# Performance work log

Hardware: AMD Instinct MI355X
Metric: run time of the kernel (lower is better)

## Reference

```python
import math
import jax, jax.numpy as jnp
from jax import lax

D_MODEL = 1024
BATCH = 2
SEQ = 8192
DEPTH = 4

GRID_W = 64
CTX_LEN = 256
EPS = 1e-6

GDN_QK_HEADS = 8
GDN_V_HEADS = 16
GDN_HEAD_DIM = 128
GDN_QK_W = GDN_QK_HEADS * GDN_HEAD_DIM
GDN_V_W = GDN_V_HEADS * GDN_HEAD_DIM
GDN_QKV_W = 2 * GDN_QK_W + GDN_V_W
GDN_IN_W = GDN_QKV_W + GDN_V_W + 4 * GDN_V_HEADS
GDN_CHUNK = 64

LRU_W = D_MODEL
LRU_BLOCKS = 4
LRU_BS = LRU_W // LRU_BLOCKS
RG_C = 8.0

CONV_W = 4
CONV_LEFT = 2

N_GDN = (DEPTH + 1) // 2
N_LRU = DEPTH // 2


def rmsnorm(x, g):
    xf = x.astype(jnp.float32)
    y = xf * lax.rsqrt(jnp.mean(xf * xf, axis=-1, keepdims=True) + EPS)
    return y.astype(x.dtype) * g


def l2norm(x):
    xf = x.astype(jnp.float32)
    return (xf * lax.rsqrt(jnp.sum(xf * xf, axis=-1, keepdims=True) + EPS)).astype(x.dtype)


def short_conv(x, w):
    T = x.shape[1]
    xp = jnp.pad(x, ((0, 0), (CONV_LEFT, CONV_W - 1 - CONV_LEFT), (0, 0)))
    out = xp[:, 0:T] * w[0]
    for j in range(1, CONV_W):
        out = out + xp[:, j:j + T] * w[j]
    return out


def to_col_major(t, rows):
    B, T, D = t.shape
    return t.reshape(B, rows, GRID_W, D).transpose(0, 2, 1, 3).reshape(B, T, D)


def from_col_major(t, rows):
    B, T, D = t.shape
    return t.reshape(B, GRID_W, rows, D).transpose(0, 2, 1, 3).reshape(B, T, D)


def chunk_gated_delta(q, k, v, g, beta, s0):
    out_dtype = v.dtype
    q, k, v, g, beta = (t.astype(jnp.float32) for t in (q, k, v, g, beta))
    B, T, H, DK = q.shape
    DV = v.shape[-1]
    C = GDN_CHUNK
    N = T // C
    ch = lambda t: t.reshape(B, N, C, H, -1).transpose(0, 3, 1, 2, 4)
    q, k, v = ch(q), ch(k), ch(v)
    g = g.reshape(B, N, C, H).transpose(0, 3, 1, 2)
    beta = beta.reshape(B, N, C, H).transpose(0, 3, 1, 2)
    g = jnp.cumsum(g, axis=-1)
    tril = jnp.tril(jnp.ones((C, C), bool))
    strict = jnp.tril(jnp.ones((C, C), bool), -1)
    diff = g[..., :, None] - g[..., None, :]
    decay = jnp.where(tril, jnp.exp(jnp.where(tril, diff, 0.0)), 0.0)
    kb = k * beta[..., None]
    L = jnp.where(strict, jnp.einsum('bhncd,bhnsd->bhncs', kb, k) * decay, 0.0)
    eye = jnp.eye(C, dtype=jnp.float32)
    rhs = jnp.concatenate([v * beta[..., None], kb * jnp.exp(g)[..., None]], axis=-1)
    sol = lax.linalg.triangular_solve(eye + L, rhs, left_side=True, lower=True, unit_diagonal=True)
    u, w = sol[..., :DV], sol[..., DV:]
    qk = jnp.where(tril, jnp.einsum('bhncd,bhnsd->bhncs', q, k) * decay, 0.0)
    q_dec = q * jnp.exp(g)[..., None]
    k_dec = k * jnp.exp(g[..., -1:] - g)[..., None]
    g_last = jnp.exp(g[..., -1])

    def step(S, xs):
        qk_i, u_i, w_i, qd_i, kd_i, gl_i = xs
        v_new = u_i - jnp.einsum('bhcd,bhde->bhce', w_i, S)
        o = jnp.einsum('bhcd,bhde->bhce', qd_i, S) + jnp.einsum('bhcs,bhse->bhce', qk_i, v_new)
        S = S * gl_i[..., None, None] + jnp.einsum('bhcd,bhce->bhde', kd_i, v_new)
        return S, o

    xs = tuple(jnp.moveaxis(t, 2, 0) for t in (qk, u, w, q_dec, k_dec, g_last))
    S, o = lax.scan(step, s0.astype(jnp.float32), xs)
    o = o.transpose(1, 0, 3, 2, 4).reshape(B, T, H, DV)
    return o.astype(out_dtype), S


def gdn_sequence(h, w_in, conv_w, a_log, dt_bias, norm_g, w_out, s0):
    B, T, _ = h.shape
    proj = h @ w_in
    qkv, z, ab = jnp.split(proj, [GDN_QKV_W, GDN_QKV_W + GDN_V_W], axis=-1)
    qkv = jax.nn.silu(short_conv(qkv, conv_w))
    q, k, v = jnp.split(qkv, [GDN_QK_W, 2 * GDN_QK_W], axis=-1)
    rep = GDN_V_HEADS // GDN_QK_HEADS
    q = jnp.repeat(l2norm(q.reshape(B, T, GDN_QK_HEADS, GDN_HEAD_DIM)) * (GDN_HEAD_DIM ** -0.5), rep, axis=2)
    k = jnp.repeat(l2norm(k.reshape(B, T, GDN_QK_HEADS, GDN_HEAD_DIM)), rep, axis=2)
    v = v.reshape(B, T, GDN_V_HEADS, GDN_HEAD_DIM)
    ab = ab.reshape(B, T, 2, 2, GDN_V_HEADS).astype(jnp.float32)
    g = -jnp.exp(a_log) * jax.nn.softplus(ab[..., 0, :] + dt_bias)
    beta = jax.nn.sigmoid(ab[..., 1, :])
    o_f, s_f = chunk_gated_delta(q, k, v, g[:, :, 0], beta[:, :, 0], s0[0])
    fl = lambda t: jnp.flip(t, axis=1)
    o_b, s_b = chunk_gated_delta(fl(q), fl(k), fl(v), fl(g[:, :, 1]), fl(beta[:, :, 1]), s0[1])
    o = o_f + fl(o_b)
    o = rmsnorm(o, norm_g) * jax.nn.silu(z).reshape(B, T, GDN_V_HEADS, GDN_HEAD_DIM)
    y = o.reshape(B, T, GDN_V_W) @ w_out
    return y, jnp.stack([s_f, s_b])


def gdn_mixer(h_ctx, h_lat, w_in, conv_w, a_log, dt_bias, norm_g, w_out):
    B = h_ctx.shape[0]
    s0 = jnp.zeros((2, B, GDN_V_HEADS, GDN_HEAD_DIM, GDN_HEAD_DIM), jnp.float32)
    y_ctx, s_ctx = gdn_sequence(h_ctx, w_in, conv_w, a_log, dt_bias, norm_g, w_out, s0)
    y_lat, _ = gdn_sequence(h_lat, w_in, conv_w, a_log, dt_bias, norm_g, w_out, s_ctx)
    return y_ctx, y_lat


def linear_scan(a, b, h0):
    def combine(l, r):
        return (l[0] * r[0], r[0] * l[1] + r[1])
    a_cum, h = lax.associative_scan(combine, (a, b), axis=1)
    return a_cum * h0[:, None] + h


def rglru_sequence(h, w_in, conv_w, conv_b, w_r, b_r, w_i, b_i, lam, w_out, h0):
    B, T, _ = h.shape
    xb, gate = jnp.split(h @ w_in, [LRU_W], axis=-1)
    xc = short_conv(xb, conv_w) + conv_b
    xblk = xc.reshape(B, T, LRU_BLOCKS, LRU_BS)
    r = jax.nn.sigmoid(jnp.einsum('btnc,dncs->btdns', xblk, w_r).reshape(B, T, 2, LRU_W) + b_r)
    i = jax.nn.sigmoid(jnp.einsum('btnc,dncs->btdns', xblk, w_i).reshape(B, T, 2, LRU_W) + b_i)
    log_a = -RG_C * r.astype(jnp.float32) * jax.nn.softplus(-lam.astype(jnp.float32))
    a = jnp.exp(log_a)
    b = jnp.sqrt(-jnp.expm1(2.0 * log_a)) * (i.astype(jnp.float32) * xc.astype(jnp.float32)[:, :, None])
    h_f = linear_scan(a[:, :, 0], b[:, :, 0], h0[0])
    h_b = jnp.flip(linear_scan(jnp.flip(a[:, :, 1], 1), jnp.flip(b[:, :, 1], 1), h0[1]), 1)
    y = ((h_f + h_b).astype(h.dtype) * jax.nn.silu(gate)) @ w_out
    return y, jnp.stack([h_f[:, -1], h_b[:, 0]])


def rglru_mixer(h_ctx, h_lat, w_in, conv_w, conv_b, w_r, b_r, w_i, b_i, lam, w_out):
    B = h_ctx.shape[0]
    h0 = jnp.zeros((2, B, LRU_W), jnp.float32)
    y_ctx, h_ctx_state = rglru_sequence(h_ctx, w_in, conv_w, conv_b, w_r, b_r, w_i, b_i, lam, w_out, h0)
    y_lat, _ = rglru_sequence(h_lat, w_in, conv_w, conv_b, w_r, b_r, w_i, b_i, lam, w_out, h_ctx_state)
    return y_ctx, y_lat


def setup_inputs(seed: int = 0) -> dict:
    key = jax.random.key(seed)
    ks = jax.random.split(key, 24)
    nrm = lambda k, shape, s: jax.random.normal(k, shape, jnp.float32) * s
    x = nrm(ks[0], (BATCH, SEQ, D_MODEL), 1.0)
    c = nrm(ks[1], (BATCH, D_MODEL), 1.0)
    ctx = nrm(ks[2], (BATCH, CTX_LEN, D_MODEL), 1.0)
    c_ctx = nrm(ks[3], (D_MODEL,), 1.0)
    mod_w = nrm(ks[4], (DEPTH, D_MODEL, 3 * D_MODEL), 0.5 * D_MODEL ** -0.5)
    mod_b = nrm(ks[5], (DEPTH, 3 * D_MODEL), 0.02)
    norm_g = 1.0 + nrm(ks[6], (DEPTH, D_MODEL), 0.02)
    gdn_w_in = nrm(ks[7], (N_GDN, D_MODEL, GDN_IN_W), D_MODEL ** -0.5)
    gdn_conv = nrm(ks[8], (N_GDN, CONV_W, GDN_QKV_W), CONV_W ** -0.5)
    gdn_a_log = jnp.log(jax.random.uniform(ks[9], (N_GDN, 2, GDN_V_HEADS), jnp.float32, 1.0, 16.0))
    dt = jnp.exp(jax.random.uniform(ks[10], (N_GDN, 2, GDN_V_HEADS), jnp.float32, math.log(1e-3), math.log(1e-1)))
    gdn_dt_bias = dt + jnp.log(-jnp.expm1(-dt))
    gdn_norm_g = 1.0 + nrm(ks[11], (N_GDN, GDN_HEAD_DIM), 0.02)
    gdn_w_out = nrm(ks[12], (N_GDN, GDN_V_W, D_MODEL), GDN_V_W ** -0.5)
    lru_w_in = nrm(ks[13], (N_LRU, D_MODEL, 2 * LRU_W), D_MODEL ** -0.5)
    lru_conv_w = nrm(ks[14], (N_LRU, CONV_W, LRU_W), CONV_W ** -0.5)
    lru_conv_b = nrm(ks[15], (N_LRU, LRU_W), 0.02)
    lru_w_r = nrm(ks[16], (N_LRU, 2, LRU_BLOCKS, LRU_BS, LRU_BS), LRU_BS ** -0.5)
    lru_b_r = nrm(ks[17], (N_LRU, 2, LRU_W), 0.02)
    lru_w_i = nrm(ks[18], (N_LRU, 2, LRU_BLOCKS, LRU_BS, LRU_BS), LRU_BS ** -0.5)
    lru_b_i = nrm(ks[19], (N_LRU, 2, LRU_W), 0.02)
    a0 = jax.random.uniform(ks[20], (N_LRU, 2, LRU_W), jnp.float32, 0.9, 0.999)
    s = a0 ** (1.0 / RG_C)
    lru_lambda = jnp.log(s) - jnp.log1p(-s)
    lru_w_out = nrm(ks[21], (N_LRU, LRU_W, D_MODEL), LRU_W ** -0.5)
    final_g = 1.0 + nrm(ks[22], (D_MODEL,), 0.02)
    return {"x": x, "c": c, "ctx": ctx, "c_ctx": c_ctx,
            "mod_w": mod_w, "mod_b": mod_b, "norm_g": norm_g,
            "gdn_w_in": gdn_w_in, "gdn_conv": gdn_conv, "gdn_a_log": gdn_a_log,
            "gdn_dt_bias": gdn_dt_bias, "gdn_norm_g": gdn_norm_g, "gdn_w_out": gdn_w_out,
            "lru_w_in": lru_w_in, "lru_conv_w": lru_conv_w, "lru_conv_b": lru_conv_b,
            "lru_w_r": lru_w_r, "lru_b_r": lru_b_r, "lru_w_i": lru_w_i, "lru_b_i": lru_b_i,
            "lru_lambda": lru_lambda, "lru_w_out": lru_w_out, "final_g": final_g}


def reference(x, c, ctx, c_ctx, mod_w, mod_b, norm_g, gdn_w_in, gdn_conv, gdn_a_log, gdn_dt_bias,
              gdn_norm_g, gdn_w_out, lru_w_in, lru_conv_w, lru_conv_b, lru_w_r, lru_b_r, lru_w_i, lru_b_i,
              lru_lambda, lru_w_out, final_g):
    rows = x.shape[1] // GRID_W
    sc = jax.nn.silu(c)
    sc_ctx = jax.nn.silu(c_ctx)
    for i in range(DEPTH):
        shift, scale, gate = jnp.split(sc @ mod_w[i] + mod_b[i], 3, axis=-1)
        shift_c, scale_c, gate_c = jnp.split(sc_ctx @ mod_w[i] + mod_b[i], 3, axis=-1)
        h_lat = rmsnorm(x, norm_g[i]) * (1.0 + scale[:, None]) + shift[:, None]
        h_ctx = rmsnorm(ctx, norm_g[i]) * (1.0 + scale_c) + shift_c
        col_major = (i + i // 2) % 2 == 1
        if col_major:
            h_lat = to_col_major(h_lat, rows)
        j = i // 2
        if i % 2 == 0:
            y_ctx, y_lat = gdn_mixer(h_ctx, h_lat, gdn_w_in[j], gdn_conv[j], gdn_a_log[j],
                                     gdn_dt_bias[j], gdn_norm_g[j], gdn_w_out[j])
        else:
            y_ctx, y_lat = rglru_mixer(h_ctx, h_lat, lru_w_in[j], lru_conv_w[j], lru_conv_b[j],
                                       lru_w_r[j], lru_b_r[j], lru_w_i[j], lru_b_i[j],
                                       lru_lambda[j], lru_w_out[j])
        if col_major:
            y_lat = from_col_major(y_lat, rows)
        x = x + gate[:, None] * y_lat
        if i < DEPTH - 1:
            ctx = ctx + gate_c * y_ctx
    return rmsnorm(x, final_g)
```

## Files before the change

kernel.hip:

```cpp
#include <hip/hip_runtime.h>
#include <hip/hip_cooperative_groups.h>
#include <stdint.h>
#include <cstdio>
namespace cg = cooperative_groups;

typedef unsigned short bfu;
using bf16x8 = __attribute__((ext_vector_type(8))) short;
using f32x4 = __attribute__((ext_vector_type(4))) float;

#define DI __device__ __forceinline__
constexpr int NTHR = 512;
constexpr int D = 1024, SEQ = 8192, CTX = 256, TPB = 8448, M = 16896;
constexpr int NCH = 132;

DI int opaque_tid() { int t = threadIdx.x; asm volatile("" : "+v"(t)); return t; }
DI int opaque_bid() { int b = blockIdx.x; asm volatile("" : "+s"(b)); return b; }

#define XB_TMO      128
#define XB_XCNT(j)  (256  + 64 * (j))
#define XB_XSUB(j)  (1280 + 64 * (j))
#define XB_XGEN(j)  (2304 + 64 * (j))
#define XB_TOP      3328
#define XB_TOPGEN   3392
#define XCD_BAR_WORDS 3456
// ... 77 lines not shown
            if (og + 1u == (tg + 1u) * nx) xb_add(&bar[XB_TOPGEN], 1u);
            else XB_SPIN(xb_ld(&bar[XB_TOPGEN]) == tg, bar);
            xb_add(&bar[XB_XGEN(b.x)], 1u);
            asm volatile("s_waitcnt vmcnt(0)" ::: "memory");
        } else {
            XB_SPIN(xb_ld(&bar[XB_XGEN(b.x)]) == gen, bar);
            asm volatile("s_waitcnt vmcnt(0)" ::: "memory");
        }
    }
    __syncthreads();
}


constexpr size_t OFF_BAR = 268435456 - 16384;
DI void light_barrier(unsigned* cnt, unsigned target) {
  asm volatile("s_waitcnt vmcnt(0)" ::: "memory");
  __syncthreads();
  if (threadIdx.x == 0) {
    xb_add(cnt, 1u);
    unsigned sp = 0;
    while (xb_ld(cnt) < target) { __builtin_amdgcn_s_sleep(1); if (++sp > (1u << 22)) break; }
  }
  __syncthreads();
}
typedef __attribute__((ext_vector_type(2))) float f32x2_t;
typedef __attribute__((ext_vector_type(2))) __bf16 bf16x2_t;
DI uint32_t pack2(float a, float b) { f32x2_t v = {a, b}; return __builtin_bit_cast(uint32_t, __builtin_convertvector(v, bf16x2_t)); }
DI bfu f2bf(float x) { return (bfu)(pack2(x, x) & 0xffffu); }
DI float bf2f(bfu x) { return __uint_as_float(((uint32_t)x) << 16); }
DI float sigmoid_f(float x) { return __builtin_amdgcn_rcpf(1.f + __expf(-x)); }
DI float silu_f(float x) { return x * sigmoid_f(x); }
DI float one_minus_exp(float y) { return y > -0.03f ? -y * (1.f + y * (0.5f + y * 0.16666667f)) : 1.f - __expf(y); }
DI float softplus_f(float x) { return x > 20.f ? x : log1pf(__expf(x)); }
DI float wave_sum(float v) {
#pragma unroll
  for (int o = 32; o >= 1; o >>= 1) v += __shfl_xor(v, o);
  return v;
}

struct Params {
  const float *x, *c, *ctx, *c_ctx, *mod_w, *mod_b, *norm_g, *gdn_w_in, *gdn_conv, *gdn_a_log, *gdn_dt_bias, *gdn_norm_g,
      *gdn_w_out, *lru_w_in, *lru_conv_w, *lru_conv_b, *lru_w_r, *lru_b_r, *lru_w_i, *lru_b_i, *lru_lambda, *lru_w_out, *final_g;
  float* out;
  char* ws;
};

constexpr size_t OFF_MOD = 0;
constexpr size_t OFF_CTXRES = OFF_MOD + 147456;
constexpr size_t OFF_WT = OFF_CTXRES + 2097152;
constexpr size_t OFF_H = OFF_WT + 8650752;
constexpr size_t OFF_L = OFF_H + 34603008;
constexpr size_t OFF_PROJ = OFF_L;
constexpr size_t OFF_HALO = OFF_PROJ + 138412032;
constexpr size_t OFF_O = OFF_HALO + 6488064;
constexpr size_t OFF_OCTX2 = OFF_O + 69206016;
constexpr size_t OFF_GG = OFF_OCTX2 + 2097152;
constexpr size_t OFF_GB = OFF_GG + 2162688;
constexpr size_t END_GDN = OFF_GB + 2162688;
constexpr size_t OFF_XB = OFF_L;
constexpr size_t OFF_SG = OFF_XB + 34603008;
constexpr size_t OFF_LA = OFF_SG + 34603008;
constexpr size_t OFF_BB = OFF_LA + 69206016;
constexpr size_t OFF_CP = OFF_BB + 69206016;
constexpr size_t OFF_CH = OFF_CP + 2162688;
constexpr size_t OFF_CI = OFF_CH + 2162688;
constexpr size_t OFF_SPL = OFF_CI + 2162688;
constexpr size_t END_LRU = OFF_SPL + 8192;
static_assert(END_GDN <= 268435456, "ws overflow gdn");
static_assert(END_LRU <= 268435456, "ws overflow lru");

DI int res_row(int m, bool colmajor) {
  int b = m / TPB, p = m - b * TPB;
  if (p < CTX) return -(b * CTX + p) - 1;
  int s = p - CTX;
  int t = colmajor ? ((s & 127) * 64 + (s >> 7)) : s;
  return b * SEQ + t;
}
DI int chain_row(int b, int dir, int pos) {
  int p = dir == 0 ? pos : (pos < CTX ? (CTX - 1 - pos) : (TPB + CTX - 1 - pos));
  return b * TPB + p;
}

template <class BaseF>
DI void transpose_phase(const float* __restrict__ src, int ld, int K, int nrows, bfu* __restrict__ dst, BaseF basef, char* smem) {
  float* tile = (float*)smem;
  const int tid = opaque_tid();
  const int rt = nrows / 64, kt = K / 64;
  for (int t = opaque_bid(); t < rt * kt; t += gridDim.x) {
    const int r0 = (t / kt) * 64, k0 = (t % kt) * 64;
    {
      const int rr = tid & 63;
      const long base = basef(r0 + rr);
#pragma unroll
      for (int i = 0; i < 8; ++i) {
        const int kk = i * 8 + (tid >> 6);
        tile[kk * 65 + rr] = base < 0 ? 0.f : src[base + (long)(k0 + kk) * ld];
      }
    }
    __syncthreads();
#pragma unroll
    for (int i = 0; i < 8; ++i) {
      const int e = i * 512 + tid;
      const int rr = e >> 6, kk = e & 63;
      dst[(size_t)(r0 + rr) * K + k0 + kk] = f2bf(tile[kk * 65 + rr]);
    }
    __syncthreads();
  }
}

template <class Epi, class KOff>
DI void gemm_phase(const bfu* __restrict__ A, int lda, const bfu* __restrict__ Bt, int ldb, int K, int Mt, int Nt, KOff koff,
                   Epi epi, char* smem, bool gdnmap = false) {
  bfu* As = (bfu*)smem;
  bfu* Bs = As + 2 * 256 * 72;
  const int ntiles = Mt * Nt;
  const int nk = K / 64;
  int tile = opaque_bid();
  if (tile >= ntiles) return;
  const int tid = opaque_tid(), lane = tid & 63, wid = tid >> 6;
  const int wm = wid >> 1, wn = wid & 1;
  const int r16 = lane & 15, quad = lane >> 4;
  const int arow = tid >> 3, akq = tid & 7;
  uint4 p0, p1, p2, p3, p4, p5, q0, q1, q2, q3, q4, q5;
#define G_LOAD(x0, x1, x2, x3, x4, x5, kt_) do { const bfu* ap_ = ag + (kt_) * 64; const bfu* bp_ = bg + (kt_) * 64; \
      x0 = *(const uint4*)(ap_); x1 = *(const uint4*)(ap_ + (size_t)64 * lda); x2 = *(const uint4*)(ap_ + (size_t)128 * lda); x3 = *(const uint4*)(ap_ + (size_t)192 * lda); \
      x4 = *(const uint4*)(bp_); x5 = *(const uint4*)(bp_ + (size_t)64 * ldb); } while (0)
#define G_STORE(x0, x1, x2, x3, x4, x5, buf_) do { bfu* as_ = As + ((buf_) * 256 + arow) * 72 + akq * 8; bfu* bs_ = Bs + ((buf_) * 128 + arow) * 72 + akq * 8; \
      *(uint4*)(as_) = x0; *(uint4*)(as_ + 64 * 72) = x1; *(uint4*)(as_ + 128 * 72) = x2; *(uint4*)(as_ + 192 * 72) = x3; \
      *(uint4*)(bs_) = x4; *(uint4*)(bs_ + 64 * 72) = x5; } while (0)
#define R0 p0, p1, p2, p3, p4, p5
#define R1 q0, q1, q2, q3, q4, q5
#define G_LOADR(R, kt_) G_LOAD(R, kt_)
#define G_STORER(R, buf_) G_STORE(R, buf_)
#define G_COMPUTE(buf_) do { _Pragma("unroll") for (int ks_ = 0; ks_ < 2; ++ks_) { bf16x8 af[4], bfr[4]; \
      _Pragma("unroll") for (int i = 0; i < 4; ++i) af[i] = *(const bf16x8*)(As + ((buf_) * 256 + wm * 64 + i * 16 + r16) * 72 + ks_ * 32 + quad * 8); \
      _Pragma("unroll") for (int j = 0; j < 4; ++j) bfr[j] = *(const bf16x8*)(Bs + ((buf_) * 128 + wn * 64 + j * 16 + r16) * 72 + ks_ * 32 + quad * 8); \
      _Pragma("unroll") for (int i = 0; i < 4; ++i) _Pragma("unroll") for (int j = 0; j < 4; ++j) \
        acc[i][j] = __builtin_amdgcn_mfma_f32_16x16x32_bf16(af[i], bfr[j], acc[i][j], 0, 0, 0); } } while (0)
  int mt = tile / Nt, nt = tile - mt * Nt;
#define M_BASE(mt_) (gdnmap ? (((mt_) / 34) * TPB + (((mt_) % 34) == 0 ? 0 : 254 + 253 * (((mt_) % 34) - 1))) : (mt_) * 256)
  const bfu* ag = A + (size_t)(M_BASE(mt) + arow) * lda + koff(nt) + akq * 8;
  const bfu* bg = Bt + (size_t)(nt * 128 + arow) * ldb + akq * 8;
  G_LOADR(R0, 0);
  G_LOADR(R1, 1);
  if (__builtin_amdgcn_readfirstlane(tid) >= 256) __builtin_amdgcn_s_setprio(1);
  for (;;) {
    const int cm0 = M_BASE(mt), cn0 = nt * 128, cnt = nt;
    f32x4 acc[4][4];
#pragma unroll
    for (int i = 0; i < 4; ++i)
#pragma unroll
      for (int j = 0; j < 4; ++j) acc[i][j] = f32x4{0.f, 0.f, 0.f, 0.f};
    G_STORER(R0, 0);
    p0 = q0; p1 = q1; p2 = q2; p3 = q3; p4 = q4; p5 = q5;
    G_LOADR(R1, 2);
    __syncthreads();
    for (int kt = 0; kt < nk; kt += 2) {
      G_STORER(R0, 1);
      if (kt + 3 < nk) G_LOADR(R0, kt + 3);
      G_COMPUTE(0);
      __syncthreads();
      if (kt + 2 < nk) G_STORER(R1, 0);
      if (kt + 4 < nk) G_LOADR(R1, kt + 4);
      G_COMPUTE(1);
      __syncthreads();
    }
    tile += gridDim.x;
    const bool more = tile < ntiles;
    if (more) {
      mt = tile / Nt; nt = tile - mt * Nt;
      ag = A + (size_t)(M_BASE(mt) + arow) * lda + koff(nt) + akq * 8;
      bg = Bt + (size_t)(nt * 128 + arow) * ldb + akq * 8;
      G_LOADR(R0, 0);
      G_LOADR(R1, 1);
    }
    float* Cs = (float*)smem;
#pragma unroll
    for (int i = 0; i < 4; ++i)
#pragma unroll
      for (int j = 0; j < 4; ++j)
#pragma unroll
        for (int e = 0; e < 4; ++e) Cs[(wm * 64 + i * 16 + quad * 4 + e) * 132 + wn * 64 + j * 16 + r16] = acc[i][j][e];
    __syncthreads();
    epi(cm0, cn0, cnt, Cs, tid);
    __syncthreads();
    if (!more) break;
  }
  __builtin_amdgcn_s_setprio(0);
#undef G_LOAD
#undef G_STORE
#undef G_LOADR
#undef G_STORER
#undef R0
#undef R1
#undef G_COMPUTE
#undef M_BASE
}

struct KOffZero { DI int operator()(int) const { return 0; } };
struct KOffLruGate { DI int operator()(int nt) const { return (nt >> 3) * 256; } };

DI void ld8(const float* Cs, int row, int col8, float (&v)[8]) {
  const float4 a = *(const float4*)(Cs + row * 132 + col8), b = *(const float4*)(Cs + row * 132 + col8 + 4);
  v[0] = a.x; v[1] = a.y; v[2] = a.z; v[3] = a.w; v[4] = b.x; v[5] = b.y; v[6] = b.z; v[7] = b.w;
}
DI uint4 pack8(const float (&v)[8]) { uint4 o = {pack2(v[0], v[1]), pack2(v[2], v[3]), pack2(v[4], v[5]), pack2(v[6], v[7])}; return o; }
DI void unpack8(const uint4 u, float (&v)[8]) {
  v[0] = __uint_as_float(u.x << 16); v[1] = __uint_as_float(u.x & 0xffff0000u); v[2] = __uint_as_float(u.y << 16); v[3] = __uint_as_float(u.y & 0xffff0000u);
  v[4] = __uint_as_float(u.z << 16); v[5] = __uint_as_float(u.z & 0xffff0000u); v[6] = __uint_as_float(u.w << 16); v[7] = __uint_as_float(u.w & 0xffff0000u);
}

struct EpiGdn1 {
  bfu* proj; bfu* halo; float* ab;
  DI void operator()(int m0, int n0, int nt, const float* Cs, int tid) const {
    if (nt < 32) {
#pragma unroll
      for (int k = 0; k < 8; ++k) {
        const int c = tid + 512 * k, row = c >> 4, col8 = (c & 15) * 8;
        float v[8]; ld8(Cs, row, col8, v);
        const uint4 pv = pack8(v);
        const int m = m0 + row, n = n0 + col8;
        *(uint4*)(proj + (size_t)m * 4096 + n) = pv;
        const int r = m & 63, T = m >> 6;
        if (r >= 62 && T + 1 < 264) *(uint4*)(halo + ((size_t)(T + 1) * 3 + (r - 62)) * 4096 + n) = pv;
        if (r == 0 && T >= 1) *(uint4*)(halo + ((size_t)(T - 1) * 3 + 2) * 4096 + n) = pv;
      }
    } else {
#pragma unroll
      for (int k = 0; k < 4; ++k) {
        const int c = tid + 512 * k, row = c >> 3, col8 = (c & 7) * 8;
        float v[8]; ld8(Cs, row, col8, v);
        float* dst = ab + (size_t)(m0 + row) * 64 + col8;
        *(float4*)dst = float4{v[0], v[1], v[2], v[3]};
        *(float4*)(dst + 4) = float4{v[4], v[5], v[6], v[7]};
      }
    }
  }
};

struct EpiGdn1Conv {
  bfu* proj; float* ab; const float* cw;
  DI void operator()(int m0, int n0, int nt, const float* Cs, int tid) const {
    const int b = m0 / TPB, p0 = m0 - b * TPB;
    int vlo, vhi, olo, ohi;
    if (p0 == 0) { vlo = 0; vhi = 256; olo = 0; ohi = 256; }
    else { const int s0 = p0 - CTX; vlo = s0 < 0 ? -s0 : 0; vhi = SEQ - s0 < 256 ? SEQ - s0 : 256; olo = 2; ohi = vhi < 255 ? vhi : 255; }
    if (nt < 32) {
      const int col8 = (tid & 15) * 8, n = n0 + col8;
      float w[4][8];
#pragma unroll
      for (int j = 0; j < 4; ++j) {
        const float4 w0 = *(const float4*)(cw + j * 4096 + n), w1 = *(const float4*)(cw + j * 4096 + n + 4);
        w[j][0] = w0.x; w[j][1] = w0.y; w[j][2] = w0.z; w[j][3] = w0.w; w[j][4] = w1.x; w[j][5] = w1.y; w[j][6] = w1.z; w[j][7] = w1.w;
      }
#pragma unroll
      for (int k = 0; k < 8; ++k) {
        const int row = (tid >> 4) + 32 * k;
        float y[8];
#pragma unroll
        for (int e = 0; e < 8; ++e) y[e] = 0.f;
#pragma unroll
        for (int j = 0; j < 4; ++j) {
          const int rr = row - 2 + j;
          if (rr >= vlo && rr < vhi) {
            float x[8]; ld8(Cs, rr, col8, x);
#pragma unroll
            for (int e = 0; e < 8; ++e) y[e] += w[j][e] * x[e];
          }
        }
        float ss = 0.f;
#pragma unroll
        for (int e = 0; e < 8; ++e) { y[e] = silu_f(y[e]); ss += y[e] * y[e]; }
        if (n0 < 2048) {
#pragma unroll
          for (int off = 8; off >= 1; off >>= 1) ss += __shfl_xor(ss, off);
          float sc = rsqrtf(ss + 1e-6f);
          if (n0 < 1024) sc *= 0.08838834764831845f;
#pragma unroll
          for (int e = 0; e < 8; ++e) y[e] *= sc;
// ... 105 lines not shown
        w[j][0] = w0.x; w[j][1] = w0.y; w[j][2] = w0.z; w[j][3] = w0.w; w[j][4] = w1.x; w[j][5] = w1.y; w[j][6] = w1.z; w[j][7] = w1.w;
      }
      {
        const float4 b0 = *(const float4*)(cb + n), b1 = *(const float4*)(cb + n + 4);
        bias[0] = b0.x; bias[1] = b0.y; bias[2] = b0.z; bias[3] = b0.w; bias[4] = b1.x; bias[5] = b1.y; bias[6] = b1.z; bias[7] = b1.w;
      }
#pragma unroll
      for (int k = 0; k < 8; ++k) {
        const int row = (tid >> 4) + 32 * k;
        if (row >= olo && row < ohi) {
          float y[8];
#pragma unroll
          for (int e = 0; e < 8; ++e) y[e] = bias[e];
#pragma unroll
          for (int j = 0; j < 4; ++j) {
            const int rr = row - 2 + j;
            if (rr >= vlo && rr < vhi) {
              float x[8]; ld8(Cs, rr, col8, x);
#pragma unroll
              for (int e = 0; e < 8; ++e) y[e] += w[j][e] * x[e];
            }
          }
          *(uint4*)(xc + (size_t)(m0 + row) * 1024 + n) = pack8(y);
        }
      }
    } else {
#pragma unroll
      for (int k = 0; k < 8; ++k) {
        const int row = (tid >> 4) + 32 * k;
        if (row >= olo && row < ohi) {
          float v[8]; ld8(Cs, row, col8, v);
#pragma unroll
          for (int e = 0; e < 8; ++e) v[e] = silu_f(v[e]);
          *(uint4*)(sg + (size_t)(m0 + row) * 1024 + n - 1024) = pack8(v);
        }
      }
    }
  }
};

struct EpiLruGate {
  const bfu* xc; bfu* la; bfu* bb; const float* b_r; const float* b_i; const float* spl;
  DI void operator()(int m0, int n0, int nt, const float* Cs, int tid) const {
#pragma unroll
    for (int k = 0; k < 4; ++k) {
      const int c = tid + 512 * k, row = c >> 3, g = (c >> 2) & 1, c4 = c & 3;
      const int grp = (n0 >> 6) + g;
      const int cg8 = grp & 7, d = (grp >> 3) & 1, nblk = grp >> 4;
      const int ch = nblk * 256 + cg8 * 32 + c4 * 8;
      float vr[8], vi[8], xv[8];
      ld8(Cs, row, g * 64 + c4 * 8, vr);
      ld8(Cs, row, g * 64 + 32 + c4 * 8, vi);
      const int m = m0 + row;
      unpack8(*(const uint4*)(xc + (size_t)m * 1024 + ch), xv);
      float lo[8], bo[8];
#pragma unroll
      for (int e = 0; e < 8; ++e) {
        const float r = sigmoid_f(vr[e] + b_r[d * 1024 + ch + e]);
        const float ig = sigmoid_f(vi[e] + b_i[d * 1024 + ch + e]);
        const float loga = -8.0f * r * spl[d * 1024 + ch + e];
        lo[e] = loga;
        bo[e] = __builtin_amdgcn_sqrtf(one_minus_exp(2.0f * loga)) * (ig * xv[e]);
      }
      *(uint4*)(la + ((size_t)m * 2 + d) * 1024 + ch) = pack8(lo);
      *(uint4*)(bb + ((size_t)m * 2 + d) * 1024 + ch) = pack8(bo);
    }
  }
};

DI void mod_phase(const Params& p, float* mod, char* smem) {
  float* sc = (float*)smem;
  float* red = sc + 3 * 1024;
  const int tid = opaque_tid(), lane = tid & 63, wid = tid >> 6;
  for (int i = tid; i < 3 * 1024; i += NTHR) {
    const int v = i >> 10, k = i & 1023;
    const float cv = v < 2 ? p.c[v * 1024 + k] : p.c_ctx[k];
    sc[i] = silu_f(cv);
  }
  __syncthreads();
  for (int t = opaque_bid(); t < 192; t += gridDim.x) {
    const int l = t / 48, n = (t % 48) * 64 + lane;
    const float* w = p.mod_w + (size_t)l * 1024 * 3072 + n;
    float a0 = 0.f, a1 = 0.f, a2 = 0.f;
    for (int k0 = wid * 128; k0 < wid * 128 + 128; k0 += 32) {
      float wv[32];
#pragma unroll
      for (int u = 0; u < 32; ++u) wv[u] = w[(size_t)(k0 + u) * 3072];
#pragma unroll
      for (int u = 0; u < 32; ++u) { a0 += sc[k0 + u] * wv[u]; a1 += sc[1024 + k0 + u] * wv[u]; a2 += sc[2048 + k0 + u] * wv[u]; }
    }
    red[(wid * 3 + 0) * 64 + lane] = a0; red[(wid * 3 + 1) * 64 + lane] = a1; red[(wid * 3 + 2) * 64 + lane] = a2;
    __syncthreads();
    if (tid < 192) {
      const int v = tid >> 6;
      float s = 0.f;
      for (int w8 = 0; w8 < 8; ++w8) s += red[(w8 * 3 + v) * 64 + lane];
      mod[((size_t)l * 3 + v) * 3072 + n] = s + p.mod_b[l * 3072 + n];
    }
    __syncthreads();
  }
}

DI void norm_phase(const float* xsrc, const float* ctxres, const float* ng, const float* modl, bool colmajor, bfu* h) {
  const int tid = opaque_tid(), lane = tid & 63, wid = tid >> 6;
  const int nw = gridDim.x * 8;
  for (int m0 = opaque_bid() * 8 + wid; m0 < M; m0 += 2 * nw) {
    const float* src[2]; int vv[2]; bool ok[2];
    float4 xv[2][4];
#pragma unroll
    for (int u = 0; u < 2; ++u) {
      const int m = m0 + u * nw;
      ok[u] = m < M;
      const int rr = res_row(ok[u] ? m : m0, colmajor);
      if (rr >= 0) { src[u] = xsrc + (size_t)rr * 1024; vv[u] = rr >> 13; } else { src[u] = ctxres + (size_t)(-rr - 1) * 1024; vv[u] = 2; }
#pragma unroll
      for (int i = 0; i < 4; ++i) xv[u][i] = *(const float4*)(src[u] + i * 256 + lane * 4);
    }
#pragma unroll
    for (int u = 0; u < 2; ++u) {
      float ss = 0.f;
#pragma unroll
      for (int i = 0; i < 4; ++i) ss += xv[u][i].x * xv[u][i].x + xv[u][i].y * xv[u][i].y + xv[u][i].z * xv[u][i].z + xv[u][i].w * xv[u][i].w;
      ss = wave_sum(ss);
      const float rstd = rsqrtf(ss * (1.0f / 1024.0f) + 1e-6f);
      const float* shift = modl + vv[u] * 3072;
      const float* scale = shift + 1024;
      if (ok[u]) {
#pragma unroll
        for (int i = 0; i < 4; ++i) {
          const int k = i * 256 + lane * 4;
          const float4 g = *(const float4*)(ng + k), sc = *(const float4*)(scale + k), sh = *(const float4*)(shift + k);
          uint2 ov = {pack2(xv[u][i].x * rstd * g.x * (1.f + sc.x) + sh.x, xv[u][i].y * rstd * g.y * (1.f + sc.y) + sh.y),
                      pack2(xv[u][i].z * rstd * g.z * (1.f + sc.z) + sh.z, xv[u][i].w * rstd * g.w * (1.f + sc.w) + sh.w)};
          *(uint2*)(h + (size_t)(m0 + u * nw) * 1024 + k) = ov;
        }
      }
    }
  }
}

DI void final_norm_phase(float* x, const float* fg) {
  const int lane = opaque_tid() & 63, wid = opaque_tid() >> 6;
  for (int r = opaque_bid() * 8 + wid; r < 2 * SEQ; r += gridDim.x * 8) {
    float* src = x + (size_t)r * 1024;
    float4 xv[4];
    float ss = 0.f;
#pragma unroll
    for (int i = 0; i < 4; ++i) {
      xv[i] = *(const float4*)(src + i * 256 + lane * 4);
      ss += xv[i].x * xv[i].x + xv[i].y * xv[i].y + xv[i].z * xv[i].z + xv[i].w * xv[i].w;
    }
    ss = wave_sum(ss);
    const float rstd = rsqrtf(ss * (1.0f / 1024.0f) + 1e-6f);
#pragma unroll
    for (int i = 0; i < 4; ++i) {
      const int k = i * 256 + lane * 4;
      const float4 g = *(const float4*)(fg + k);
      float4 o = {xv[i].x * rstd * g.x, xv[i].y * rstd * g.y, xv[i].z * rstd * g.z, xv[i].w * rstd * g.w};
      *(float4*)(src + k) = o;
    }
  }
}

DI void ld2(const bfu* ptr, float& a, float& b) {
  const uint32_t v = *(const uint32_t*)ptr;
  a = __uint_as_float(v << 16);
  b = __uint_as_float(v & 0xffff0000u);
}

DI void gdn_conv_phase(bfu* proj, const bfu* halo, const float* cw) {
  const int lane = opaque_tid() & 63, wid = opaque_tid() >> 6;
  for (int task = opaque_bid() * 8 + wid; task < 264 * 32; task += gridDim.x * 8) {
// ... 552 lines not shown
#pragma unroll
      for (int u = 0; u < 11; ++u) { H = pv[u] * H + hv[u]; P *= pv[u]; }
      gp[g * 32 + cl] = P; gh[g * 32 + cl] = H;
    }
    __syncthreads();
    if (g < 12) {
      float carry = 0.f;
      for (int q = 0; q < g; ++q) carry = gp[q * 32 + cl] * carry + gh[q * 32 + cl];
#pragma unroll
      for (int u = 0; u < 11; ++u) {
        ci[((size_t)bd * NCH + g * 11 + u) * 1024 + ch] = carry;
        carry = pv[u] * carry + hv[u];
      }
    }
    __syncthreads();
  }
}
DI void lru_scan3(const bfu* la, const bfu* bb, const float* ci, const bfu* sg, bfu* y) {
  const int total = 2 * NCH * 512;
  for (int e = opaque_bid() * NTHR + opaque_tid(); e < total; e += gridDim.x * NTHR) {
    const int ch = (e & 511) * 2, r = e >> 9;
    const int tc = r % NCH, b = r / NCH;
    const int jb = tc < 4 ? 3 - tc : 135 - tc;
    const int mbase = b * TPB + tc * 64;
    float2 cv = *(const float2*)(ci + ((size_t)(b * 2 + 1) * NCH + jb) * 1024 + ch);
    float c0 = cv.x, c1 = cv.y;
    {
      const bfu* lp = la + ((size_t)(mbase + 63) * 2 + 1) * 1024 + ch;
      const bfu* bp = bb + ((size_t)(mbase + 63) * 2 + 1) * 1024 + ch;
      bfu* yp = y + (size_t)(mbase + 63) * 1024 + ch;
      for (int t8 = 0; t8 < 64; t8 += 16) {
        uint32_t lv[16], bv[16];
#pragma unroll
        for (int u = 0; u < 16; ++u) { lv[u] = *(const uint32_t*)(lp - (t8 + u) * 2048); bv[u] = *(const uint32_t*)(bp - (t8 + u) * 2048); }
#pragma unroll
        for (int u = 0; u < 16; ++u) {
          c0 = __expf(__uint_as_float(lv[u] << 16)) * c0 + __uint_as_float(bv[u] << 16);
          c1 = __expf(__uint_as_float(lv[u] & 0xffff0000u)) * c1 + __uint_as_float(bv[u] & 0xffff0000u);
          *(uint32_t*)(yp - (t8 + u) * 1024) = pack2(c0, c1);
        }
      }
    }
    cv = *(const float2*)(ci + ((size_t)(b * 2 + 0) * NCH + tc) * 1024 + ch);
    c0 = cv.x; c1 = cv.y;
    {
      const bfu* lp = la + ((size_t)mbase * 2 + 0) * 1024 + ch;
      const bfu* bp = bb + ((size_t)mbase * 2 + 0) * 1024 + ch;
      bfu* yp = y + (size_t)mbase * 1024 + ch;
      const bfu* sp = sg + (size_t)mbase * 1024 + ch;
      for (int t8 = 0; t8 < 64; t8 += 16) {
        uint32_t lv[16], bv[16], yv[16], sv[16];
#pragma unroll
        for (int u = 0; u < 16; ++u) {
          lv[u] = *(const uint32_t*)(lp + (t8 + u) * 2048); bv[u] = *(const uint32_t*)(bp + (t8 + u) * 2048);
          yv[u] = *(const uint32_t*)(yp + (t8 + u) * 1024); sv[u] = *(const uint32_t*)(sp + (t8 + u) * 1024);
        }
#pragma unroll
        for (int u = 0; u < 16; ++u) {
          c0 = __expf(__uint_as_float(lv[u] << 16)) * c0 + __uint_as_float(bv[u] << 16);
          c1 = __expf(__uint_as_float(lv[u] & 0xffff0000u)) * c1 + __uint_as_float(bv[u] & 0xffff0000u);
          const float o0 = (c0 + __uint_as_float(yv[u] << 16)) * __uint_as_float(sv[u] << 16);
          const float o1 = (c1 + __uint_as_float(yv[u] & 0xffff0000u)) * __uint_as_float(sv[u] & 0xffff0000u);
          *(uint32_t*)(yp + (t8 + u) * 1024) = pack2(o0, o1);
        }
      }
    }
  }
}

struct BaseIdent { DI long operator()(int r) const { return r; } };
struct BaseGdnIn { DI long operator()(int r) const { return r < 4096 ? (long)r : (r < 4160 ? (long)(6144 + r - 4096) : -1L); } };
struct BaseGdnZ { DI long operator()(int r) const { return 4096 + r; } };
struct BaseLruGate {
  int kind;
  DI long operator()(int r) const {
    const int k = (r >> 5) & 1;
    if (k != kind) return -1L;
    const int cc = r & 31, grp = r >> 6;
    const int cg8 = grp & 7, d = (grp >> 3) & 1, nb = grp >> 4;
    return (long)(d * 4 + nb) * 65536 + cg8 * 32 + cc;
  }
};

DI void lru_gate_transpose(const float* wr, const float* wi, bfu* dst, char* smem) {
  float* tile = (float*)smem;
  const int tid = opaque_tid();
  for (int t = opaque_bid(); t < 64 * 4; t += gridDim.x) {
    const int r0 = (t >> 2) * 64, k0 = (t & 3) * 64;
    {
      const int rr = tid & 63;
      const long b_r = BaseLruGate{0}(r0 + rr), b_i = BaseLruGate{1}(r0 + rr);
      const float* src = b_r >= 0 ? wr + b_r : wi + b_i;
#pragma unroll
      for (int i = 0; i < 8; ++i) {
        const int kk = i * 8 + (tid >> 6);
        tile[kk * 65 + rr] = src[(long)(k0 + kk) * 256];
      }
    }
    __syncthreads();
#pragma unroll
    for (int i = 0; i < 8; ++i) {
      const int e = i * 512 + tid;
      const int rr = e >> 6, kk = e & 63;
      dst[(size_t)(r0 + rr) * 256 + k0 + kk] = f2bf(tile[kk * 65 + rr]);
    }
    __syncthreads();
  }
}

__global__ void __launch_bounds__(NTHR) fwd_megakernel(Params p) {
  cg::grid_group grid = cg::this_grid();
  __shared__ __attribute__((aligned(16))) char smem[151552];
  __shared__ uint4 xb_words;
  if (threadIdx.x == 0) xb_words = make_uint4(0u, 0u, 0u, 0u);
  __syncthreads();
  const XcdBarrier gbar = xcd_barrier_post((unsigned*)(p.ws + OFF_BAR), (volatile LAS unsigned*)&xb_words);
  char* ws = p.ws;
  float* mod = (float*)(ws + OFF_MOD);
  float* ctxres = (float*)(ws + OFF_CTXRES);
  bfu* wt = (bfu*)(ws + OFF_WT);
  bfu* h = (bfu*)(ws + OFF_H);

  mod_phase(p, mod, smem);
  transpose_phase(p.gdn_w_in, 6208, 1024, 4224, wt, BaseGdnIn(), smem);
  for (int i = opaque_bid() * NTHR + opaque_tid(); i < 512 * 1024 / 4; i += gridDim.x * NTHR)
    ((float4*)ctxres)[i] = ((const float4*)p.ctx)[i];
  grid.sync();

  unsigned lb_count = 0;
  for (int layer = 0; layer < 4; ++layer) {
    const int j = layer >> 1;
    const bool colmajor = ((layer + layer / 2) & 1) == 1;
    const float* xsrc = layer == 0 ? p.x : p.out;
    const float* modl = mod + (size_t)layer * 3 * 3072;
    if ((layer & 1) == 0) {
      bfu* proj = (bfu*)(ws + OFF_PROJ);
      bfu* halo = (bfu*)(ws + OFF_HALO);
      bfu* o = (bfu*)(ws + OFF_O);
      bfu* octx2 = (bfu*)(ws + OFF_OCTX2);
      float* gab = (float*)(ws + OFF_GG);
      const float* w_in = p.gdn_w_in + (size_t)j * 1024 * 6208;
      if (layer != 0) transpose_phase(w_in, 6208, 1024, 4224, wt, BaseGdnIn(), smem);
      norm_phase(xsrc, ctxres, p.norm_g + layer * 1024, modl, colmajor, h);
      xcd_barrier(gbar);
      gemm_phase(h, 1024, wt, 1024, 1024, 68, 33, KOffZero(),
                 EpiGdn1Conv{proj, gab, p.gdn_conv + (size_t)j * 4 * 4096}, smem, true);
      xcd_barrier(gbar);
      gdn_chunked(proj, gab, p.gdn_a_log + j * 32, p.gdn_dt_bias + j * 32, h, (float*)halo, o, octx2, smem, gbar, lb_count);
      norm_phase(xsrc, ctxres, p.norm_g + layer * 1024, modl, colmajor, h);
      transpose_phase(w_in, 6208, 1024, 2048, wt, BaseGdnZ(), smem);
      transpose_phase(p.gdn_w_out + (size_t)j * 2048 * 1024, 1024, 2048, 1024, wt + 2048 * 1024, BaseIdent(), smem);
      xcd_barrier(gbar);
      gemm_phase(h, 1024, wt, 1024, 1024, 66, 16, KOffZero(), EpiZGate{o, octx2, p.gdn_norm_g + j * 128}, smem);
      xcd_barrier(gbar);
      gemm_phase(o, 2048, wt + 2048 * 1024, 2048, 2048, 66, 8, KOffZero(),
                 EpiResid{xsrc, p.out, ctxres, modl, colmajor, layer < 3}, smem);
      xcd_barrier(gbar);
    } else {
      bfu* xb = (bfu*)(ws + OFF_XB);
      bfu* sg = (bfu*)(ws + OFF_SG);
      bfu* la = (bfu*)(ws + OFF_LA);
      bfu* bb = (bfu*)(ws + OFF_BB);
      float* cp = (float*)(ws + OFF_CP);
      float* chh = (float*)(ws + OFF_CH);
      float* ci = (float*)(ws + OFF_CI);
      bfu* xc = xb;
      bfu* yin = h;
      bfu* wt_in = wt;
      bfu* wt_gate = wt + 2048 * 1024;
      bfu* wt_out = wt_gate + 4096 * 256;
      transpose_phase(p.lru_w_in + (size_t)j * 1024 * 2048, 2048, 1024, 2048, wt_in, BaseIdent(), smem);
      lru_gate_transpose(p.lru_w_r + (size_t)j * 2 * 4 * 65536, p.lru_w_i + (size_t)j * 2 * 4 * 65536, wt_gate, smem);
      transpose_phase(p.lru_w_out + (size_t)j * 1024 * 1024, 1024, 1024, 1024, wt_out, BaseIdent(), smem);
      norm_phase(xsrc, ctxres, p.norm_g + layer * 1024, modl, colmajor, h);
      float* spl = (float*)(ws + OFF_SPL);
      for (int i = opaque_bid() * NTHR + opaque_tid(); i < 2048; i += gridDim.x * NTHR) spl[i] = softplus_f(-p.lru_lambda[j * 2048 + i]);
      xcd_barrier(gbar);
      gemm_phase(h, 1024, wt_in, 1024, 1024, 68, 16, KOffZero(),
                 EpiLruInConv{xc, sg, p.lru_conv_w + (size_t)j * 4 * 1024, p.lru_conv_b + j * 1024}, smem, true);
      xcd_barrier(gbar);
      gemm_phase(xc, 1024, wt_gate, 256, 256, 66, 32, KOffLruGate(),
                 EpiLruGate{xc, la, bb, p.lru_b_r + j * 2048, p.lru_b_i + j * 2048, spl}, smem);
      xcd_barrier(gbar);
      lru_scan1(la, bb, cp, chh);
      xcd_barrier(gbar);
      lru_scan2(cp, chh, ci, smem);
      xcd_barrier(gbar);
      lru_scan3(la, bb, ci, sg, yin);
      xcd_barrier(gbar);
      gemm_phase(yin, 1024, wt_out, 1024, 1024, 66, 8, KOffZero(),
                 EpiResid{xsrc, p.out, ctxres, modl, colmajor, layer < 3}, smem);
      xcd_barrier(gbar);
    }
  }
  final_norm_phase(p.out, p.final_g);
}

extern "C" void kernel_launch(void* const* d_in, const int* in_sizes, int n_in, void* d_out, int out_size, void* d_ws,
                              size_t ws_size, hipStream_t stream) {
  static int grid_blocks = 0;
  if (!grid_blocks) {
    int dev = 0, cus = 0, per_cu = 0;
    (void)hipGetDevice(&dev);
    (void)hipDeviceGetAttribute(&cus, hipDeviceAttributeMultiprocessorCount, dev);
    (void)hipOccupancyMaxActiveBlocksPerMultiprocessor(&per_cu, fwd_megakernel, NTHR, 0);
    if (per_cu > 1) per_cu = 1;
    grid_blocks = cus * per_cu;
  }
  Params p{};
  p.x = (const float*)d_in[0]; p.c = (const float*)d_in[1]; p.ctx = (const float*)d_in[2]; p.c_ctx = (const float*)d_in[3];
  p.mod_w = (const float*)d_in[4]; p.mod_b = (const float*)d_in[5]; p.norm_g = (const float*)d_in[6];
  p.gdn_w_in = (const float*)d_in[7]; p.gdn_conv = (const float*)d_in[8]; p.gdn_a_log = (const float*)d_in[9];
  p.gdn_dt_bias = (const float*)d_in[10]; p.gdn_norm_g = (const float*)d_in[11]; p.gdn_w_out = (const float*)d_in[12];
  p.lru_w_in = (const float*)d_in[13]; p.lru_conv_w = (const float*)d_in[14]; p.lru_conv_b = (const float*)d_in[15];
  p.lru_w_r = (const float*)d_in[16]; p.lru_b_r = (const float*)d_in[17]; p.lru_w_i = (const float*)d_in[18];
  p.lru_b_i = (const float*)d_in[19]; p.lru_lambda = (const float*)d_in[20]; p.lru_w_out = (const float*)d_in[21];
  p.final_g = (const float*)d_in[22];
  p.out = (float*)d_out;
  p.ws = (char*)d_ws;
  (void)hipMemsetAsync((char*)d_ws + OFF_BAR, 0, 16384, stream);
  void* args[] = {&p};
  hipError_t e = hipLaunchCooperativeKernel((void*)fwd_megakernel, dim3(grid_blocks), dim3(NTHR), args, 0, stream);
  if (e != hipSuccess) fprintf(stderr, "cooperative launch failed: %s (grid %d)\n", hipGetErrorString(e), grid_blocks);
}
```

Baseline: 3.759 ms.

## Overlap next-layer weight transposes with idle blocks in output GEMM tail

Next-layer weight transposes (LRU in/gate/out weights after a GDN layer, GDN input weights after the first LRU layer) now run on the blocks left idle in the last wave of the preceding output-projection GEMM, instead of as separate phases. LRU transposed weights move to other workspace regions (halo and gate buffers) so they don't clash with weights still in use. The aim is to hide transpose latency in the GEMM tail imbalance. It also halves the unroll of the modulation matvec weight loads. The risk is workspace aliasing, and imbalance if the tail is small relative to the transpose work.

```diff
diff --git a/kernel.hip b/kernel.hip
--- a/kernel.hip
+++ b/kernel.hip
@@ -183,11 +183,13 @@
 }
 
 template <class BaseF>
-DI void transpose_phase(const float* __restrict__ src, int ld, int K, int nrows, bfu* __restrict__ dst, BaseF basef, char* smem) {
+DI void transpose_phase(const float* __restrict__ src, int ld, int K, int nrows, bfu* __restrict__ dst, BaseF basef, char* smem,
+                        int t_start = -1, int t_stride = 0) {
   float* tile = (float*)smem;
   const int tid = opaque_tid();
   const int rt = nrows / 64, kt = K / 64;
-  for (int t = opaque_bid(); t < rt * kt; t += gridDim.x) {
+  if (t_start < 0) { t_start = opaque_bid(); t_stride = gridDim.x; }
+  for (int t = t_start; t < rt * kt; t += t_stride) {
     const int r0 = (t / kt) * 64, k0 = (t % kt) * 64;
     {
       const int rr = tid & 63;
@@ -209,9 +211,10 @@
   }
 }
 
-template <class Epi, class KOff>
+struct NoFill { DI void operator()(int, int) const {} };
+template <class Epi, class KOff, class Fill = NoFill>
 DI void gemm_phase(const bfu* __restrict__ A, int lda, const bfu* __restrict__ Bt, int ldb, int K, int Mt, int Nt, KOff koff,
-                   Epi epi, char* smem, bool gdnmap = false) {
+                   Epi epi, char* smem, bool gdnmap = false, Fill fill = Fill()) {
   bfu* As = (bfu*)smem;
   bfu* Bs = As + 2 * 256 * 72;
   const int ntiles = Mt * Nt;
@@ -296,6 +299,10 @@
 #undef R1
 #undef G_COMPUTE
 #undef M_BASE
+  {
+    const int rem = ntiles % (int)gridDim.x, bidf = opaque_bid();
+    if (rem != 0 && bidf >= rem) fill(bidf - rem, (int)gridDim.x - rem);
+  }
 }
 
 struct KOffZero { DI int operator()(int) const { return 0; } };
@@ -567,12 +574,12 @@
     const int l = t / 48, n = (t % 48) * 64 + lane;
     const float* w = p.mod_w + (size_t)l * 1024 * 3072 + n;
     float a0 = 0.f, a1 = 0.f, a2 = 0.f;
-    for (int k0 = wid * 128; k0 < wid * 128 + 128; k0 += 32) {
-      float wv[32];
-#pragma unroll
-      for (int u = 0; u < 32; ++u) wv[u] = w[(size_t)(k0 + u) * 3072];
-#pragma unroll
-      for (int u = 0; u < 32; ++u) { a0 += sc[k0 + u] * wv[u]; a1 += sc[1024 + k0 + u] * wv[u]; a2 += sc[2048 + k0 + u] * wv[u]; }
+    for (int k0 = wid * 128; k0 < wid * 128 + 128; k0 += 16) {
+      float wv[16];
+#pragma unroll
+      for (int u = 0; u < 16; ++u) wv[u] = w[(size_t)(k0 + u) * 3072];
+#pragma unroll
+      for (int u = 0; u < 16; ++u) { a0 += sc[k0 + u] * wv[u]; a1 += sc[1024 + k0 + u] * wv[u]; a2 += sc[2048 + k0 + u] * wv[u]; }
     }
     red[(wid * 3 + 0) * 64 + lane] = a0; red[(wid * 3 + 1) * 64 + lane] = a1; red[(wid * 3 + 2) * 64 + lane] = a2;
     __syncthreads();
@@ -1291,10 +1298,11 @@
   }
 };
 
-DI void lru_gate_transpose(const float* wr, const float* wi, bfu* dst, char* smem) {
+DI void lru_gate_transpose(const float* wr, const float* wi, bfu* dst, char* smem, int t_start = -1, int t_stride = 0) {
   float* tile = (float*)smem;
   const int tid = opaque_tid();
-  for (int t = opaque_bid(); t < 64 * 4; t += gridDim.x) {
+  if (t_start < 0) { t_start = opaque_bid(); t_stride = gridDim.x; }
+  for (int t = t_start; t < 64 * 4; t += t_stride) {
     const int r0 = (t >> 2) * 64, k0 = (t & 3) * 64;
     {
       const int rr = tid & 63;
@@ -1316,6 +1324,20 @@
     __syncthreads();
   }
 }
+
+
+struct FillLruWeights {
+  const float* w_in; const float* w_r; const float* w_i; const float* w_out; bfu* wt_in; bfu* wt_gate; bfu* wt_out; char* smem;
+  DI void operator()(int start, int stride) const {
+    transpose_phase(w_in, 2048, 1024, 2048, wt_in, BaseIdent(), smem, start, stride);
+    lru_gate_transpose(w_r, w_i, wt_gate, smem, start, stride);
+    transpose_phase(w_out, 1024, 1024, 1024, wt_out, BaseIdent(), smem, start, stride);
+  }
+};
+struct FillGdnIn {
+  const float* w_in; bfu* wt; char* smem;
+  DI void operator()(int start, int stride) const { transpose_phase(w_in, 6208, 1024, 4224, wt, BaseGdnIn(), smem, start, stride); }
+};
 
 __global__ void __launch_bounds__(NTHR) fwd_megakernel(Params p) {
   cg::grid_group grid = cg::this_grid();
@@ -1349,7 +1371,6 @@
       bfu* octx2 = (bfu*)(ws + OFF_OCTX2);
       float* gab = (float*)(ws + OFF_GG);
       const float* w_in = p.gdn_w_in + (size_t)j * 1024 * 6208;
-      if (layer != 0) transpose_phase(w_in, 6208, 1024, 4224, wt, BaseGdnIn(), smem);
       norm_phase(xsrc, ctxres, p.norm_g + layer * 1024, modl, colmajor, h);
       xcd_barrier(gbar);
       gemm_phase(h, 1024, wt, 1024, 1024, 68, 33, KOffZero(),
@@ -1363,7 +1384,9 @@
       gemm_phase(h, 1024, wt, 1024, 1024, 66, 16, KOffZero(), EpiZGate{o, octx2, p.gdn_norm_g + j * 128}, smem);
       xcd_barrier(gbar);
       gemm_phase(o, 2048, wt + 2048 * 1024, 2048, 2048, 66, 8, KOffZero(),
-                 EpiResid{xsrc, p.out, ctxres, modl, colmajor, layer < 3}, smem);
+                 EpiResid{xsrc, p.out, ctxres, modl, colmajor, layer < 3}, smem, false,
+                 FillLruWeights{p.lru_w_in + (size_t)j * 1024 * 2048, p.lru_w_r + (size_t)j * 2 * 4 * 65536, p.lru_w_i + (size_t)j * 2 * 4 * 65536,
+                                p.lru_w_out + (size_t)j * 1024 * 1024, (bfu*)(ws + OFF_HALO), (bfu*)(ws + OFF_GG), (bfu*)(ws + OFF_GG) + 4096 * 256, smem});
       xcd_barrier(gbar);
     } else {
       bfu* xb = (bfu*)(ws + OFF_XB);
@@ -1375,12 +1398,9 @@
       float* ci = (float*)(ws + OFF_CI);
       bfu* xc = xb;
       bfu* yin = h;
-      bfu* wt_in = wt;
-      bfu* wt_gate = wt + 2048 * 1024;
+      bfu* wt_in = (bfu*)(ws + OFF_HALO);
+      bfu* wt_gate = (bfu*)(ws + OFF_GG);
       bfu* wt_out = wt_gate + 4096 * 256;
-      transpose_phase(p.lru_w_in + (size_t)j * 1024 * 2048, 2048, 1024, 2048, wt_in, BaseIdent(), smem);
-      lru_gate_transpose(p.lru_w_r + (size_t)j * 2 * 4 * 65536, p.lru_w_i + (size_t)j * 2 * 4 * 65536, wt_gate, smem);
-      transpose_phase(p.lru_w_out + (size_t)j * 1024 * 1024, 1024, 1024, 1024, wt_out, BaseIdent(), smem);
       norm_phase(xsrc, ctxres, p.norm_g + layer * 1024, modl, colmajor, h);
       float* spl = (float*)(ws + OFF_SPL);
       for (int i = opaque_bid() * NTHR + opaque_tid(); i < 2048; i += gridDim.x * NTHR) spl[i] = softplus_f(-p.lru_lambda[j * 2048 + i]);
@@ -1397,8 +1417,13 @@
       xcd_barrier(gbar);
       lru_scan3(la, bb, ci, sg, yin);
       xcd_barrier(gbar);
-      gemm_phase(yin, 1024, wt_out, 1024, 1024, 66, 8, KOffZero(),
-                 EpiResid{xsrc, p.out, ctxres, modl, colmajor, layer < 3}, smem);
+      if (layer == 1)
+        gemm_phase(yin, 1024, wt_out, 1024, 1024, 66, 8, KOffZero(),
+                   EpiResid{xsrc, p.out, ctxres, modl, colmajor, layer < 3}, smem, false,
+                   FillGdnIn{p.gdn_w_in + (size_t)1 * 1024 * 6208, wt, smem});
+      else
+        gemm_phase(yin, 1024, wt_out, 1024, 1024, 66, 8, KOffZero(),
+                   EpiResid{xsrc, p.out, ctxres, modl, colmajor, layer < 3}, smem);
       xcd_barrier(gbar);
     }
   }
```

New measurement: 3.741 ms, median of 2. About the same (-0.5%).
